# Kernel tuning notes

Hardware: AMD Instinct MI355X
Metric: run time of the kernel (lower is better)

Reference implementation:

```python
import math
import jax, jax.numpy as jnp
from jax import lax
import numpy as np

D_MODEL = 2048
BATCH = 1
SEQ = 8192
DEPTH = 4

BRANCH_WIDTH = 1024
N_BRANCH = 3
DIL_PAIRS = ((128, 1), (512, 4), (2048, 16))
N_DIL_GROUPS = 3
A_HEADS = 8
A_HEAD_DIM = 128
HY_BANDS = 16
HY_EMB_DIM = 1 + 2 * HY_BANDS
HY_FFN = 64
HY_ORDER = 2
HY_SHORT = 3
HY_TARGET = 1e-2
HY_FAST_PCT = 0.3
HY_SLOW_PCT = 1.5
C_HEADS = 8
C_QK_DIM = 64
C_V_DIM = 128
Q_BLOCK = 128
N_BUCKETS = 32
REL_MAX_DIST = 1024
N_BIAS_HEADS = N_DIL_GROUPS * A_HEADS + C_HEADS
NORM_EPS = 1e-6
NEG = -1e30

A_QKV_COLS = N_DIL_GROUPS * 3 * A_HEADS * A_HEAD_DIM
B_IN_COLS = (HY_ORDER + 1) * BRANCH_WIDTH
C_QKV_COLS = 2 * 2 * C_HEADS * C_QK_DIM + C_HEADS * C_V_DIM
MERGE_COLS = N_BRANCH * D_MODEL
COL_SIZES = (A_QKV_COLS, BRANCH_WIDTH, B_IN_COLS, BRANCH_WIDTH, C_QKV_COLS, BRANCH_WIDTH, MERGE_COLS)
IN_COLS = int(sum(COL_SIZES))
SPLITS = [int(s) for s in np.cumsum(COL_SIZES)[:-1]]


def rms_norm(x, g):
    xf = x.astype(jnp.float32)
    y = xf * lax.rsqrt(jnp.mean(xf * xf, axis=-1, keepdims=True) + NORM_EPS)
    return (y * g.astype(jnp.float32)).astype(x.dtype)


def t5_bucket(rel):
    nb = N_BUCKETS // 2
    max_exact = nb // 2
    ret = (rel > 0).astype(jnp.int32) * nb
    n = jnp.abs(rel)
    nf = jnp.maximum(n, 1).astype(jnp.float32)
    large = max_exact + (jnp.log(nf / max_exact) / math.log(REL_MAX_DIST / max_exact) * (nb - max_exact)).astype(jnp.int32)
    large = jnp.minimum(large, nb - 1)
    return ret + jnp.where(n < max_exact, n, large)


def dilated_group(q, k, v, bias_tab, dil, reach):
    B, S, H, hd = q.shape
    n = S // dil
    blk = reach
    nb = -(-n // blk)
    n_pad = nb * blk

    def split_res(t):
        return t.reshape(B, n, dil, H, hd).transpose(0, 2, 3, 1, 4)

    qs, ks, vs = split_res(q), split_res(k), split_res(v)
    qb = jnp.pad(qs, ((0, 0), (0, 0), (0, 0), (0, n_pad - n), (0, 0))).reshape(B, dil, H, nb, blk, hd)

    def band(t):
        tp = jnp.pad(t, ((0, 0), (0, 0), (0, 0), (blk, n_pad - n + blk), (0, 0)))
        tb = tp.reshape(B, dil, H, nb + 2, blk, hd)
        return jnp.concatenate([tb[:, :, :, :-2], tb[:, :, :, 1:-1], tb[:, :, :, 2:]], axis=4)

    kb, vb = band(ks), band(vs)
    t_idx = jnp.arange(blk)[:, None]
    u_idx = jnp.arange(3 * blk)[None, :]
    rel = u_idx - blk - t_idx
    m_k = jnp.arange(nb)[:, None, None] * blk - blk + u_idx
    valid = (jnp.abs(rel) <= reach)[None] & (m_k >= 0) & (m_k < n)
    bias = bias_tab[t5_bucket(rel * dil)].astype(jnp.float32).transpose(2, 0, 1)
    scale = 1.0 / math.sqrt(hd)
    logits = jnp.einsum('bdhnqc,bdhnkc->bdhnqk', qb, kb, preferred_element_type=jnp.float32) * scale
    logits = jnp.where(valid[None, None, None], logits + bias[None, None, :, None], NEG)
    lse = jax.nn.logsumexp(logits, axis=-1)
    p = jnp.exp(logits - lse[..., None])
    o = jnp.einsum('bdhnqk,bdhnkc->bdhnqc', p.astype(v.dtype), vb)
    o = o.reshape(B, dil, H, n_pad, hd)[:, :, :, :n].transpose(0, 3, 1, 2, 4).reshape(B, S, H, hd)
    lse = lse.reshape(B, dil, H, n_pad)[..., :n].transpose(0, 3, 1, 2).reshape(B, S, H)
    return o, lse


def diff_attention(q, k, v, lam, bias_tab):
    B, S, H, _, dq = q.shape
    nqb = S // Q_BLOCK
    qb = q.reshape(B, nqb, Q_BLOCK, H, 2, dq).transpose(1, 0, 2, 3, 4, 5)
    kpos = jnp.arange(S)
    scale = 1.0 / math.sqrt(dq)

    def one_block(args):
        qblk, bi = args
        qpos = bi * Q_BLOCK + jnp.arange(Q_BLOCK)
        bias = bias_tab[t5_bucket(kpos[None, :] - qpos[:, None])].astype(jnp.float32).transpose(2, 0, 1)
        logits = jnp.einsum('bqhcd,bkhcd->bhcqk', qblk, k, preferred_element_type=jnp.float32) * scale
        p = jax.nn.softmax(logits + bias[None, :, None], axis=-1)
        a = p[:, :, 0] - lam * p[:, :, 1]
        return jnp.einsum('bhqk,bkhd->bqhd', a.astype(v.dtype), v)

    o = lax.map(one_block, (qb, jnp.arange(nqb)))
    return o.transpose(1, 0, 2, 3, 4).reshape(B, S, H, v.shape[-1])


def short_conv(u, w):
    C = u.shape[-1]
    pad = HY_SHORT // 2
    return lax.conv_general_dilated(u, w[:, None, :].astype(u.dtype), window_strides=(1,), padding=((pad, pad),),
                                    dimension_numbers=('NWC', 'WIO', 'NWC'), feature_group_count=C)


def hyena_filters(L, w1, b1, freq, w2, b2, w3):
    f32 = jnp.float32
    t = jnp.linspace(0.0, 1.0, L, dtype=f32)[:, None]
    w = 2.0 * math.pi * jnp.arange(L, dtype=f32)[:, None] / L
    fb = jnp.linspace(1e-4, HY_BANDS - 1, HY_BANDS, dtype=f32)[None]
    z = jnp.concatenate([t, jnp.cos(fb * w), -jnp.sin(fb * w)], axis=-1)
    freq = freq.astype(f32)
    hid = jnp.sin(freq[0] * (z @ w1.astype(f32) + b1.astype(f32)))
    hid = jnp.sin(freq[1] * (hid @ w2.astype(f32) + b2.astype(f32)))
    h = (hid @ w3.astype(f32)).reshape(L, HY_ORDER, 2, BRANCH_WIDTH)
    max_decay = math.log(HY_TARGET) / HY_FAST_PCT
    min_decay = math.log(HY_TARGET) / HY_SLOW_PCT
    deltas = jnp.linspace(min_decay, max_decay, BRANCH_WIDTH, dtype=f32)
    decay = jnp.exp(-t * jnp.abs(deltas)[None])
    return h * decay[:, None, None, :]


def fft_conv(z, h):
    L = z.shape[1]
    n = 2 * L
    Z = jnp.fft.rfft(z, n=n, axis=1)
    Hf = jnp.fft.rfft(h, n=n, axis=0)
    return jnp.fft.irfft(Z * Hf[None], n=n, axis=1)[:, :L]


def bidir_long_conv(z, h_fwd, h_bwd, skip):
    zf = z.astype(jnp.float32)
    y = fft_conv(zf, h_fwd) + jnp.flip(fft_conv(jnp.flip(zf, 1), h_bwd), 1) + skip.astype(jnp.float32) * zf
    return y.astype(z.dtype)


def setup_inputs(seed: int = 0) -> dict:
    key = jax.random.key(seed)
    ks = jax.random.split(key, 20)
    f32 = jnp.float32
    nrm = lambda k, shape, s: jax.random.normal(k, shape, f32) * s
    return {
        "x": nrm(ks[0], (BATCH, SEQ, D_MODEL), 1.0),
        "norm_g": 1.0 + nrm(ks[1], (DEPTH, D_MODEL), 0.02),
        "final_g": 1.0 + nrm(ks[2], (D_MODEL,), 0.02),
        "w_in": nrm(ks[3], (DEPTH, D_MODEL, IN_COLS), D_MODEL ** -0.5),
        "merge_b": nrm(ks[4], (DEPTH, N_BRANCH, D_MODEL), 0.02),
        "rel_bias": nrm(ks[5], (N_BUCKETS, N_BIAS_HEADS), 0.2),
        "hy_conv": nrm(ks[6], (DEPTH, HY_SHORT, B_IN_COLS), HY_SHORT ** -0.5),
        "hy_w1": nrm(ks[7], (DEPTH, HY_EMB_DIM, HY_FFN), HY_EMB_DIM ** -0.5),
        "hy_b1": nrm(ks[8], (DEPTH, HY_FFN), 0.1),
        "hy_freq": 1.0 + nrm(ks[9], (DEPTH, 2, HY_FFN), 0.05),
        "hy_w2": nrm(ks[10], (DEPTH, HY_FFN, HY_FFN), HY_FFN ** -0.5),
        "hy_b2": nrm(ks[11], (DEPTH, HY_FFN), 0.1),
        "hy_w3": nrm(ks[12], (DEPTH, HY_FFN, HY_ORDER * 2 * BRANCH_WIDTH), 0.05 * HY_FFN ** -0.5),
        "hy_skip": nrm(ks[13], (DEPTH, HY_ORDER, BRANCH_WIDTH), 0.5),
        "diff_lam": nrm(ks[14], (DEPTH, 4, C_QK_DIM), 0.1),
        "diff_g": 1.0 + nrm(ks[15], (DEPTH, C_V_DIM), 0.02),
        "w_proj": nrm(ks[16], (DEPTH, N_BRANCH, BRANCH_WIDTH, D_MODEL), BRANCH_WIDTH ** -0.5),
        "w_out": nrm(ks[17], (DEPTH, D_MODEL, D_MODEL), D_MODEL ** -0.5),
    }


def reference(x, norm_g, final_g, w_in, merge_b, rel_bias, hy_conv, hy_w1, hy_b1, hy_freq, hy_w2, hy_b2, hy_w3,
              hy_skip, diff_lam, diff_g, w_proj, w_out):
    B, S, _ = x.shape
    W = BRANCH_WIDTH
    for l in range(DEPTH):
        h = rms_norm(x, norm_g[l])
        proj = h @ w_in[l]
        a_qkv, a_gate, b_in, b_gate, c_qkv, c_gate, merge = jnp.split(proj, SPLITS, axis=-1)

        a_qkv = a_qkv.reshape(B, S, N_DIL_GROUPS, 3, A_HEADS, A_HEAD_DIM)
        outs, lses = [], []
        for g, (win, dil) in enumerate(DIL_PAIRS):
            o_g, lse_g = dilated_group(a_qkv[:, :, g, 0], a_qkv[:, :, g, 1], a_qkv[:, :, g, 2],
                                       rel_bias[:, g * A_HEADS:(g + 1) * A_HEADS], dil, win // (2 * dil))
            outs.append(o_g)
            lses.append(lse_g)
        wts = jax.nn.softmax(jnp.stack(lses), axis=0)
        a_out = jnp.einsum('gbsh,gbshd->bshd', wts, jnp.stack(outs).astype(jnp.float32)).astype(x.dtype)
        a_out = a_out.reshape(B, S, W) * jax.nn.silu(a_gate)

        u = short_conv(b_in, hy_conv[l])
        v, x1, x2 = jnp.split(u, 3, axis=-1)
        filt = hyena_filters(S, hy_w1[l], hy_b1[l], hy_freq[l], hy_w2[l], hy_b2[l], hy_w3[l])
        z = v
        for o, gate in enumerate((x1, x2)):
            z = gate * bidir_long_conv(z, filt[:, o, 0], filt[:, o, 1], hy_skip[l, o])
        b_out = z * jax.nn.silu(b_gate)

        qk_w = 2 * C_HEADS * C_QK_DIM
        cq = c_qkv[..., :qk_w].reshape(B, S, C_HEADS, 2, C_QK_DIM)
        ck = c_qkv[..., qk_w:2 * qk_w].reshape(B, S, C_HEADS, 2, C_QK_DIM)
        cv = c_qkv[..., 2 * qk_w:].reshape(B, S, C_HEADS, C_V_DIM)
        lam_init = 0.8 - 0.6 * math.exp(-0.3 * l)
        dl = diff_lam[l].astype(jnp.float32)
        lam = jnp.exp(jnp.sum(dl[0] * dl[1])) - jnp.exp(jnp.sum(dl[2] * dl[3])) + lam_init
        c_o = diff_attention(cq, ck, cv, lam, rel_bias[:, N_DIL_GROUPS * A_HEADS:])
        c_o = rms_norm(c_o, diff_g[l]) * (1.0 - lam_init)
        c_out = c_o.reshape(B, S, W) * jax.nn.silu(c_gate)

        branches = jnp.stack([a_out, b_out, c_out], axis=2)
        proj_b = jnp.einsum('bsnw,nwd->bsnd', branches, w_proj[l])
        gates = jax.nn.sigmoid(merge.reshape(B, S, N_BRANCH, D_MODEL) + merge_b[l])
        y = jnp.sum(gates * proj_b, axis=2)
        x = x + y @ w_out[l]
    return rms_norm(x, final_g)
```

## Files before the change

kernel.hip:

```cpp
#include <hip/hip_runtime.h>
#include <hip/hip_cooperative_groups.h>
#include <cstdio>
namespace cg = cooperative_groups;
#define DI __device__ __forceinline__
#define LAS __attribute__((address_space(3)))
typedef unsigned short bf16_t;
typedef short bf16x8 __attribute__((ext_vector_type(8)));
typedef short s16x4 __attribute__((ext_vector_type(4)));
typedef float f32x4 __attribute__((ext_vector_type(4)));
typedef float f32x16 __attribute__((ext_vector_type(16)));
typedef float f32x2 __attribute__((ext_vector_type(2)));
typedef float cf __attribute__((ext_vector_type(2)));
typedef __bf16 bf16x2n __attribute__((ext_vector_type(2)));
typedef unsigned u32x2 __attribute__((ext_vector_type(2)));
typedef unsigned u32x4 __attribute__((ext_vector_type(4)));

DI unsigned pk2(float lo, float hi) { f32x2 v = {lo, hi}; return __builtin_bit_cast(unsigned, __builtin_convertvector(v, bf16x2n)); }
DI float bflo(unsigned u) { return __uint_as_float(u << 16); }
DI float bfhi(unsigned u) { return __uint_as_float(u & 0xffff0000u); }
DI float silu_f(float x) { return x * __builtin_amdgcn_rcpf(1.0f + __expf(-x)); }
DI float sigm_f(float x) { return __builtin_amdgcn_rcpf(1.0f + __expf(-x)); }

DI int tidx() { int t = threadIdx.x; asm volatile("" : "+v"(t)); return t; }

// ... 40 lines not shown
constexpr int BM = 256, BK = 64, HALF = 128, HTB = HALF * BK * 2, NXCD = 8, WGM = 8;
DI int lds_byte(int r, int c) { const int st = (r >> 4) * 2 + (c >> 5), rr = r & 15, cc = c & 31, ob = rr * 64 + cc * 2; return st * 1024 + (ob ^ (((ob >> 9) & 1) << 5)); }
DI void stage_rc(int b, int& R, int& C) { const int st = b / 1024, sb = b % 1024, swz = sb ^ (((sb >> 9) & 1) << 5); R = (st >> 1) * 16 + swz / 64; C = (st & 1) * 32 + (swz % 64) / 2; }
DI int perm32(int rho) { const int n = rho >> 4, i = rho & 15; return 8 * (i >> 2) + 4 * n + (i & 3); }
struct Unit { int pm, pn; };
struct Gemm { const bf16_t* A; const bf16_t* Bt; int M, N, K; };
struct StaticOrder {
    int nM, nN, nwg, G, c;
    DI void init(int M, int N, int G_, int c_) { nM = M / BM; nN = N / BM; nwg = nM * nN; G = G_; c = c_; }
    DI bool next(int i, Unit& u) const {
        const long L = (long)i * G + c; if (L >= nwg) return false;
        int wgid = (int)L; { const int q = nwg / NXCD, r = nwg % NXCD, xcd = wgid % NXCD, off = wgid / NXCD; wgid = (xcd < r ? xcd * (q + 1) : r * (q + 1) + (xcd - r) * q) + off; }
        const int nig = WGM * nN, gid = wgid / nig, fm = gid * WGM, gsz = (nM - fm) < WGM ? (nM - fm) : WGM;
        u.pm = fm + ((wgid % nig) % gsz); u.pn = (wgid % nig) / gsz; return true;
    }
};
template <class Epi, class Sched>
DI void gemm_phase(LAS unsigned char* lds, const Gemm g, const Sched& S, const Epi& E) {
    const int tid = tidx(), wid = __builtin_amdgcn_readfirstlane(tid >> 6), lane = tid & 63, wr = wid >> 2, wc = wid & 3, fr = lane & 15, fq = lane >> 4;
    const int K = g.K, nt = K / BK;
    unsigned voffA[2], voffB[2];
#pragma unroll
    for (int i = 0; i < 2; ++i) { int R, C; stage_rc(tid * 16 + i * 8192, R, C); const int Rb = Epi::PERM ? ((R & ~31) + perm32(R & 31)) : R; voffA[i] = (unsigned)(R * K + C) * 2u; voffB[i] = (unsigned)(Rb * K + C) * 2u; }
    const size_t kstep = (size_t)(BK * 2);
    const size_t hstep = (size_t)HALF * K * 2;
    const size_t tstep = 2 * hstep;
    const unsigned ldsw = (unsigned)wid * 1024u;
    const int aoff = lds_byte(wr * 64 + fr, fq * 8), boff = lds_byte(wc * 32 + fr, fq * 8);
#define PG8_SA(b, h) (((b) * 2 + (h)) * HTB)
#define PG8_SB(b, h) ((4 + (b) * 2 + (h)) * HTB)
#define PG8_STAGE(bufoff, gbase, voff) do { _Pragma("unroll") for (int _i = 0; _i < 2; ++_i) \
        __builtin_amdgcn_global_load_lds((const unsigned*)((const char*)(gbase) + (voff)[_i]), (LAS unsigned*)(lds + (bufoff) + ldsw + _i * 8192), 16, 0, 0); } while (0)
#define PG8_LDA(dst, b, h) do { _Pragma("unroll") for (int m = 0; m < 4; ++m) _Pragma("unroll") for (int k = 0; k < 2; ++k) dst[m][k] = *(const LAS bf16x8*)(lds + PG8_SA(b, h) + aoff + m * 2048 + k * 1024); } while (0)
#define PG8_LDB(dst, b, h) do { _Pragma("unroll") for (int n = 0; n < 2; ++n) _Pragma("unroll") for (int k = 0; k < 2; ++k) dst[n][k] = *(const LAS bf16x8*)(lds + PG8_SB(b, h) + boff + n * 2048 + k * 1024); } while (0)
#define PG8_MMA(ai, bj, At, Bt) do { __builtin_amdgcn_s_setprio(1); _Pragma("unroll") for (int m = 0; m < 4; ++m) _Pragma("unroll") for (int n = 0; n < 2; ++n) _Pragma("unroll") for (int k = 0; k < 2; ++k) \
        acc[ai][bj][m][n] = __builtin_amdgcn_mfma_f32_16x16x32_bf16(Bt[n][k], At[m][k], acc[ai][bj][m][n], 0, 0, 0); __builtin_amdgcn_s_setprio(0); } while (0)
#define PG8_WAIT_V(n) asm volatile("s_waitcnt vmcnt(" #n ")" ::: "memory")
#define PG8_WAIT_L(n) asm volatile("s_waitcnt lgkmcnt(" #n ")" ::: "memory")
#define PG8_BAR __builtin_amdgcn_s_barrier()
#define PG8_SCHED __builtin_amdgcn_sched_barrier(0)
    Unit cur, nxt; int ui = 0;
    if (!S.next(0, cur)) return;
    f32x4 acc[2][2][4][2];
#pragma unroll
    for (int a = 0; a < 2; ++a)
#pragma unroll
        for (int b = 0; b < 2; ++b)
#pragma unroll
            for (int m = 0; m < 4; ++m)
#pragma unroll
                for (int n = 0; n < 2; ++n) acc[a][b][m][n] = (f32x4){0.f, 0.f, 0.f, 0.f};
    bf16x8 At[4][2], B0[2][2], B1[2][2];
    const char* cA = (const char*)g.A + (size_t)cur.pm * tstep; const char* cB = (const char*)g.Bt + (size_t)cur.pn * tstep;
    PG8_STAGE(PG8_SB(0, 0), cB, voffB); PG8_STAGE(PG8_SA(0, 0), cA, voffA); PG8_STAGE(PG8_SB(0, 1), cB + hstep, voffB); PG8_STAGE(PG8_SA(0, 1), cA + hstep, voffA);
    if (wr == 1) PG8_BAR;
    PG8_WAIT_V(4); PG8_BAR;
    PG8_STAGE(PG8_SB(1, 0), cB + kstep, voffB); PG8_STAGE(PG8_SA(1, 0), cA + kstep, voffA); PG8_STAGE(PG8_SB(1, 1), cB + hstep + kstep, voffB);
    PG8_WAIT_V(6); PG8_BAR;
    for (;;) {
        const bool has_next = S.next(ui + 1, nxt);
        const char* nA = has_next ? (const char*)g.A + (size_t)nxt.pm * tstep : cA; const char* nB = has_next ? (const char*)g.Bt + (size_t)nxt.pn * tstep : cB;
        for (int t = 0; t < nt; t += 2) {
            const bool last = (t == nt - 2);
            const char* a1 = cA + (size_t)(t + 1) * kstep;
            const char* a2 = last ? nA : cA + (size_t)(t + 2) * kstep; const char* b2 = last ? nB : cB + (size_t)(t + 2) * kstep;
            const char* a3 = a2 + kstep; const char* b3 = b2 + kstep;
            PG8_LDB(B0, 0, 0); PG8_SCHED; PG8_LDA(At, 0, 0); PG8_STAGE(PG8_SA(1, 1), a1 + hstep, voffA);
            PG8_WAIT_L(8); PG8_BAR; PG8_WAIT_L(0); PG8_MMA(0, 0, At, B0); PG8_BAR; PG8_SCHED;
            PG8_LDB(B1, 0, 1); PG8_STAGE(PG8_SB(0, 0), b2, voffB);
            PG8_BAR; PG8_WAIT_L(0); PG8_MMA(0, 1, At, B1); PG8_BAR;
            PG8_LDA(At, 0, 1); PG8_STAGE(PG8_SA(0, 0), a2, voffA);
            PG8_BAR; PG8_WAIT_L(0); PG8_MMA(1, 0, At, B0); PG8_BAR; PG8_SCHED;
            PG8_STAGE(PG8_SB(0, 1), b2 + hstep, voffB);
            PG8_WAIT_V(6); PG8_BAR; PG8_MMA(1, 1, At, B1); PG8_BAR;
            PG8_LDB(B0, 1, 0); PG8_SCHED; PG8_LDA(At, 1, 0); PG8_STAGE(PG8_SA(0, 1), a2 + hstep, voffA);
            PG8_WAIT_L(8); PG8_BAR; PG8_WAIT_L(0); PG8_MMA(0, 0, At, B0); PG8_BAR; PG8_SCHED;
            PG8_LDB(B1, 1, 1); PG8_STAGE(PG8_SB(1, 0), b3, voffB);
            PG8_BAR; PG8_WAIT_L(0); PG8_MMA(0, 1, At, B1); PG8_BAR;
            PG8_LDA(At, 1, 1); PG8_STAGE(PG8_SA(1, 0), a3, voffA);
            PG8_BAR; PG8_WAIT_L(0); PG8_MMA(1, 0, At, B0); PG8_BAR; PG8_SCHED;
            PG8_STAGE(PG8_SB(1, 1), b3 + hstep, voffB);
            PG8_WAIT_V(6); PG8_BAR; PG8_MMA(1, 1, At, B1); PG8_BAR;
        }
        E(acc, cur, wr, wc, fr, fq);
        if (!has_next) break;
#pragma unroll
        for (int a = 0; a < 2; ++a)
#pragma unroll
            for (int b = 0; b < 2; ++b)
#pragma unroll
                for (int m = 0; m < 4; ++m)
#pragma unroll
                    for (int n = 0; n < 2; ++n) acc[a][b][m][n] = (f32x4){0.f, 0.f, 0.f, 0.f};
        cur = nxt; cA = nA; cB = nB; ++ui;
    }
    PG8_WAIT_V(0);
    if (wr == 0) PG8_BAR;
    PG8_BAR;
#undef PG8_SA
#undef PG8_SB
#undef PG8_STAGE
#undef PG8_LDA
#undef PG8_LDB
#undef PG8_MMA
#undef PG8_WAIT_V
#undef PG8_WAIT_L
#undef PG8_BAR
#undef PG8_SCHED
}
}

struct EpiIn {
    static constexpr bool PERM = true;
    bf16_t* proj; bf16_t* vta; bf16_t* vtc; float* bint; LAS unsigned char* tlds;
    DI void operator()(const f32x4 (&acc)[2][2][4][2], const pg8::Unit& u, int wr, int wc, int fr, int fq) const {
        const int colt = u.pn * 256;
        int kind = 0;
        if (colt < C_AGATE) { if ((colt % 3072) >= 2048) kind = 1; }
        else if (colt >= C_BIN && colt < C_BGATE) kind = 2;
        else if (colt >= C_CQKV + 2048 && colt < C_CGATE) kind = 3;
        const int row0 = u.pm * 256 + wr * 64 + fr, col0 = colt + wc * 32 + 8 * fq;
        if (kind == 0) {
#pragma unroll
            for (int ai = 0; ai < 2; ++ai)
#pragma unroll
                for (int m = 0; m < 4; ++m) { bf16_t* rp = proj + PIDX(row0 + ai * 128 + m * 16, col0);
#pragma unroll
                    for (int bj = 0; bj < 2; ++bj) { const f32x4 a = acc[ai][bj][m][0], b = acc[ai][bj][m][1];
                        u32x4 o = {pk2(a[0], a[1]), pk2(a[2], a[3]), pk2(b[0], b[1]), pk2(b[2], b[3])}; *(u32x4*)(rp + bj * 128) = o; } }
        } else if (kind == 1 && colt >= 2 * 3072) {
            bf16_t* base = vta + (ptrdiff_t)(2 * 1024 - 2 * 3072 - 2048) * (ptrdiff_t)S;
#pragma unroll
            for (int ai = 0; ai < 2; ++ai) { const int prow = fr * (S >> 4) + ((u.pm * 256 + ai * 128 + wr * 64) >> 4);
#pragma unroll
                for (int bj = 0; bj < 2; ++bj)
#pragma unroll
                    for (int n = 0; n < 2; ++n)
#pragma unroll
                        for (int e = 0; e < 4; ++e) { u32x2 o = {pk2(acc[ai][bj][0][n][e], acc[ai][bj][1][n][e]), pk2(acc[ai][bj][2][n][e], acc[ai][bj][3][n][e])};
                            *(u32x2*)(base + (ptrdiff_t)(col0 + bj * 128 + n * 4 + e) * (ptrdiff_t)S + prow) = o; } }
        } else {
            const int lane = fr + 16 * fq, wave = wr * 4 + wc;
            LAS float* tl = (LAS float*)(tlds + wave * 2304);
            const int cl = lane >> 1, hs = lane & 1;
            const int colg = colt + wc * 32 + cl;
#pragma unroll
            for (int ai = 0; ai < 2; ++ai)
#pragma unroll
                for (int bj = 0; bj < 2; ++bj)
#pragma unroll
                    for (int m = 0; m < 4; ++m) {
                        const int rowb = u.pm * 256 + ai * 128 + wr * 64 + m * 16;
#pragma unroll
                        for (int n = 0; n < 2; ++n)
#pragma unroll
                            for (int e = 0; e < 4; ++e) tl[(8 * fq + 4 * n + e) * 17 + fr] = acc[ai][bj][m][n][e];
                        __builtin_amdgcn_wave_barrier();
                        const LAS float* tc = tl + cl * 17;
                        const int col = colg + bj * 128;
                        if (kind == 2) {
                            f32x4 o0 = {tc[8 * hs], tc[8 * hs + 1], tc[8 * hs + 2], tc[8 * hs + 3]}, o1 = {tc[8 * hs + 4], tc[8 * hs + 5], tc[8 * hs + 6], tc[8 * hs + 7]};
                            float* bp = bint + (size_t)(col - C_BIN) * S + rowb + 8 * hs;
                            *(f32x4*)bp = o0; *(f32x4*)(bp + 4) = o1;
                        } else if (kind == 3) {
                            u32x4 o = {pk2(tc[4 * hs], tc[4 * hs + 1]), pk2(tc[4 * hs + 2], tc[4 * hs + 3]), pk2(tc[8 + 4 * hs], tc[9 + 4 * hs]), pk2(tc[10 + 4 * hs], tc[11 + 4 * hs])};
                            *(u32x4*)(vtc + (size_t)(col - (C_CQKV + 2048)) * S + rowb + 8 * hs) = o;
                        } else if (colt < 3072) {
                            u32x4 o = {pk2(tc[8 * hs], tc[8 * hs + 1]), pk2(tc[8 * hs + 2], tc[8 * hs + 3]), pk2(tc[8 * hs + 4], tc[8 * hs + 5]), pk2(tc[8 * hs + 6], tc[8 * hs + 7])};
                            *(u32x4*)(vta + (size_t)(col - 2048) * S + rowb + 8 * hs) = o;
                        } else {
#pragma unroll
                            for (int k = 0; k < 2; ++k) { const int res = 2 * hs + k;
                                u32x2 o = {pk2(tc[res], tc[res + 4]), pk2(tc[res + 8], tc[res + 12])};
                                *(u32x2*)(vta + (size_t)(1024 + col - 3072 - 2048) * S + res * (S >> 2) + (rowb >> 2)) = o; }
                        }
                        __builtin_amdgcn_wave_barrier();
                    }
        }
    }
};
struct ProjOrder {
    pg8::StaticOrder so;
    DI bool next(int i, pg8::Unit& u) const { pg8::Unit b; if (!so.next(i / 3, b)) return false; const int nb = i % 3; u.pm = b.pm + 32 * nb; u.pn = b.pn + 8 * nb; return true; }
};
struct EpiProj {   static constexpr bool PERM = false;
    const bf16_t* proj; const float* mb; float* yf; bf16_t* yb;
    DI void operator()(const f32x4 (&acc)[2][2][4][2], const pg8::Unit& u, int wr, int wc, int fr, int fq) const {
        const int nb = u.pm >> 5;
        const int row0 = (u.pm & 31) * 256 + wr * 64 + fr, col0 = (u.pn & 7) * 256 + wc * 32 + 4 * fq;
        f32x4 b4[2][2];
#pragma unroll
        for (int bj = 0; bj < 2; ++bj)
#pragma unroll
            for (int n = 0; n < 2; ++n) b4[bj][n] = *(const f32x4*)(mb + nb * D + col0 + bj * 128 + n * 16);
#pragma unroll
        for (int ai = 0; ai < 2; ++ai)
#pragma unroll
            for (int mp = 0; mp < 2; ++mp) {
                u32x2 mg[2][2][2]; f32x4 yv[2][2][2];
#pragma unroll
                for (int mi = 0; mi < 2; ++mi) { const int row = row0 + ai * 128 + (2 * mp + mi) * 16;
#pragma unroll
                    for (int bj = 0; bj < 2; ++bj)
#pragma unroll
                        for (int n = 0; n < 2; ++n) { const int col = col0 + bj * 128 + n * 16;
                            mg[mi][bj][n] = *(const u32x2*)(proj + PIDX(row, C_MERGE + nb * D + col));
                            if (nb > 0) yv[mi][bj][n] = *(const f32x4*)(yf + (size_t)row * D + col); else yv[mi][bj][n] = (f32x4){0.f, 0.f, 0.f, 0.f}; } }
#pragma unroll
                for (int mi = 0; mi < 2; ++mi) { const int m = 2 * mp + mi; const int row = row0 + ai * 128 + m * 16;
#pragma unroll
                    for (int bj = 0; bj < 2; ++bj)
#pragma unroll
                        for (int n = 0; n < 2; ++n) { const int col = col0 + bj * 128 + n * 16; const f32x4 a = acc[ai][bj][m][n]; const u32x2 g2 = mg[mi][bj][n]; const f32x4 bb = b4[bj][n];
                            f32x4 v = yv[mi][bj][n];
                            v[0] += a[0] * sigm_f(bflo(g2[0]) + bb[0]); v[1] += a[1] * sigm_f(bfhi(g2[0]) + bb[1]);
                            v[2] += a[2] * sigm_f(bflo(g2[1]) + bb[2]); v[3] += a[3] * sigm_f(bfhi(g2[1]) + bb[3]);
                            if (nb < 2) *(f32x4*)(yf + (size_t)row * D + col) = v;
                            else { u32x2 o = {pk2(v[0], v[1]), pk2(v[2], v[3])}; *(u32x2*)(yb + (size_t)row * D + col) = o; } } }
            }
    }
};
struct EpiOut {   static constexpr bool PERM = false;
    const float* xold; float* xnew;
    DI void operator()(const f32x4 (&acc)[2][2][4][2], const pg8::Unit& u, int wr, int wc, int fr, int fq) const {
        const int row0 = u.pm * 256 + wr * 64 + fr, col0 = u.pn * 256 + wc * 32 + 4 * fq;
#pragma unroll
        for (int ai = 0; ai < 2; ++ai)
#pragma unroll
            for (int mp = 0; mp < 2; ++mp) {
                f32x4 xv[2][2][2];
#pragma unroll
                for (int mi = 0; mi < 2; ++mi)
#pragma unroll
                    for (int bj = 0; bj < 2; ++bj)
#pragma unroll
                        for (int n = 0; n < 2; ++n) xv[mi][bj][n] = *(const f32x4*)(xold + (size_t)(row0 + ai * 128 + (2 * mp + mi) * 16) * D + col0 + bj * 128 + n * 16);
#pragma unroll
                for (int mi = 0; mi < 2; ++mi)
#pragma unroll
                    for (int bj = 0; bj < 2; ++bj)
#pragma unroll
                        for (int n = 0; n < 2; ++n) *(f32x4*)(xnew + (size_t)(row0 + ai * 128 + (2 * mp + mi) * 16) * D + col0 + bj * 128 + n * 16) = xv[mi][bj][n] + acc[ai][bj][2 * mp + mi][n];
            }
    }
};
DI float wave_sum(float v) {
#pragma unroll
    for (int o = 1; o < 64; o <<= 1) v += __shfl_xor(v, o);
    return v;
}
typedef unsigned u32x2v __attribute__((ext_vector_type(2)));
DI float xhalf_max(float x) {
    const unsigned u = __float_as_uint(x);
    const u32x2v rr = __builtin_amdgcn_permlane32_swap(u, u, false, false);
    return fmaxf(__uint_as_float(rr[0]), __uint_as_float(rr[1]));
}
DI int crow(int reg, int h) { return (reg & 3) + 8 * (reg >> 2) + 4 * h; }
DI bf16x8 pack8(const f32x16& x, const int s) {
    u32x4 p;
    p[0] = pk2(x[8 * s + 0], x[8 * s + 1]); p[1] = pk2(x[8 * s + 2], x[8 * s + 3]);
    p[2] = pk2(x[8 * s + 4], x[8 * s + 5]); p[3] = pk2(x[8 * s + 6], x[8 * s + 7]);
    return __builtin_bit_cast(bf16x8, p);
}
#define MFMA32(a, b, c) __builtin_amdgcn_mfma_f32_32x32x16_bf16((a), (b), (c), 0, 0, 0)

DI void transpose_item(const float* Wsrc, int K, int N, bf16_t* WT, LAS float* scr, int item, int lane) {
    const int nblk = N / 64, kb = item / nblk, nb = item % nblk, k0 = 64 * kb, n0 = 64 * nb;
    const int lr = lane >> 4, lc = (lane & 15) * 4;
    f32x4 v[16];
#pragma unroll
    for (int i = 0; i < 16; ++i) v[i] = *(const f32x4*)(Wsrc + (size_t)(k0 + 4 * i + lr) * N + n0 + lc);
#pragma unroll
    for (int i = 0; i < 16; ++i) { LAS float* d = scr + (4 * i + lr) * 65 + lc; d[0] = v[i][0]; d[1] = v[i][1]; d[2] = v[i][2]; d[3] = v[i][3]; }
    __builtin_amdgcn_wave_barrier();
    const int c = lane & 7;
#pragma unroll
    for (int j = 0; j < 8; ++j) { const int n = (lane >> 3) + 8 * j; const LAS float* s = scr + (8 * c) * 65 + n;
        u32x4 o; o[0] = pk2(s[0 * 65], s[1 * 65]); o[1] = pk2(s[2 * 65], s[3 * 65]); o[2] = pk2(s[4 * 65], s[5 * 65]); o[3] = pk2(s[6 * 65], s[7 * 65]);
        *(u32x4*)(WT + (size_t)(n0 + n) * K + k0 + 8 * c) = o; }
    __builtin_amdgcn_wave_barrier();
}
DI int t5_bucket(int rel) {
    const int ret = rel > 0 ? 16 : 0; const int n = rel < 0 ? -rel : rel;
    const float nf = (float)(n > 1 ? n : 1);
    int large = 8 + (int)(logf(nf / 8.0f) / 4.852030263919617f * 8.0f);
    large = large < 15 ? large : 15;
    return ret + (n < 8 ? n : large);
}
DI void phase_prologue(const Params& p, LAS unsigned char* lds) {
    const int tid = tidx(), wave = tid >> 6, lane = tid & 63;
    const int gw = blockIdx.x * NWAVES + wave, NGW = gridDim.x * NWAVES;
    LAS float* scr = (LAS float*)(lds + wave * 16640);
    bf16_t* win_t = (bf16_t*)(p.ws + WS_WIN); bf16_t* wpr_t = (bf16_t*)(p.ws + WS_WPR); bf16_t* wout_t = (bf16_t*)(p.ws + WS_WOUT);
    constexpr int IT_IN = (D / 64) * (NIN / 64), IT_PR = (1024 / 64) * (D / 64), IT_OUT = (D / 64) * (D / 64);
    constexpr int TOT = DEPTH * IT_IN + DEPTH * 3 * IT_PR + DEPTH * IT_OUT;
    for (int it = gw; it < TOT; it += NGW) {
        int r = it;
        if (r < DEPTH * IT_IN) { const int l = r / IT_IN; transpose_item(p.in[I_WIN] + (size_t)l * D * NIN, D, NIN, win_t + (size_t)l * NIN * D, scr, r % IT_IN, lane); continue; }
        r -= DEPTH * IT_IN;
        if (r < DEPTH * 3 * IT_PR) { const int l = r / IT_PR; transpose_item(p.in[I_WPROJ] + (size_t)l * 1024 * D, 1024, D, wpr_t + (size_t)l * D * 1024, scr, r % IT_PR, lane); continue; }
        r -= DEPTH * 3 * IT_PR;
        { const int l = r / IT_OUT; transpose_item(p.in[I_WOUT] + (size_t)l * D * D, D, D, wout_t + (size_t)l * D * D, scr, r % IT_OUT, lane); }
    }
    float* bias = (float*)(p.ws + WS_BIAS);
    for (int i = blockIdx.x * NTHR + tid; i < 32 * 2049; i += gridDim.x * NTHR) {
        const int hd = i / 2049, rel = (i % 2049) - 1024;
        bias[i] = p.in[I_RELB][t5_bucket(rel) * 32 + hd] * LOG2E;
// ... 898 lines not shown
                u32x2 ov = {pk2(y0, y1), pk2(y2, y3)};
                *(u32x2*)(bout + (size_t)(t0 + ti) * 1024 + c0 + cc) = ov; } }
    }
    __syncthreads();
}

#ifndef REP_GEMMIN
#define REP_GEMMIN 1
#endif
#ifndef REP_DIFF
#define REP_DIFF 1
#endif
#ifndef REP_HYENA
#define REP_HYENA 1
#endif
#ifndef REP_MIXA
#define REP_MIXA 1
#endif
#ifndef REP_PRO
#define REP_PRO 1
#endif
#ifndef REP_SPEC
#define REP_SPEC 1
#endif
#ifndef REP_MISC
#define REP_MISC 1
#endif
#ifndef REP_PROJ
#define REP_PROJ 1
#endif
constexpr int NPH = 3 + 6 * DEPTH + 1;
typedef const Params __attribute__((address_space(4)))* ParamsK;
DI Params ldp(ParamsK pc) {
    asm volatile("" : "+s"(pc));
    Params q;
#pragma unroll
    for (int i = 0; i < 18; ++i) q.in[i] = pc->in[i];
    q.out = pc->out; q.ws = pc->ws; q.ph_lo = pc->ph_lo; q.ph_hi = pc->ph_hi;
    return q;
}
DI void run_phase(ParamsK pc, int ph, LAS unsigned char* lds) {
    if (ph == 0) { for (int rep = 0; rep < REP_PRO; ++rep) { const Params p = ldp(pc); phase_prologue(p, lds); __syncthreads(); } return; }
    if (ph == 1) { const Params p = ldp(pc); phase_tgen(p); return; }
    if (ph == 2) { for (int rep = 0; rep < REP_SPEC; ++rep) { const Params p = ldp(pc); for (int it = blockIdx.x; it < DEPTH * 2 * 256; it += gridDim.x) spectra_item(p, it, lds); } return; }
    if (ph == NPH - 1) { const Params p = ldp(pc); phase_rmsnorm((const float*)(p.ws + WS_X), p.in[I_FINALG], nullptr, p.out); return; }
    const int l = (ph - 3) / 6, sp = (ph - 3) % 6;
    if (sp == 0) { for (int rep = 0; rep < REP_MISC; ++rep) { const Params p = ldp(pc); phase_rmsnorm((l == 0) ? p.in[I_X] : (const float*)(p.ws + WS_X), p.in[I_NORMG] + l * D, (bf16_t*)(p.ws + WS_H), nullptr); } return; }
    if (sp == 1) {
        const Params p = ldp(pc);
        pg8::Gemm g{(const bf16_t*)(p.ws + WS_H), (const bf16_t*)(p.ws + WS_WIN) + (size_t)l * NIN * D, S, NIN, D};
        pg8::StaticOrder so; so.init(S, NIN, gridDim.x, blockIdx.x);
        EpiIn e{(bf16_t*)(p.ws + WS_PROJ), (bf16_t*)(p.ws + WS_VTA), (bf16_t*)(p.ws + WS_VTC), (float*)(p.ws + WS_BINT), lds + 131072};
#pragma unroll 1
        for (int rep = 0; rep < REP_GEMMIN; ++rep) { pg8::gemm_phase(lds, g, so, e); __syncthreads(); }
        return;
    }
    if (sp == 2) {
#pragma unroll 1
        for (int it = blockIdx.x; it < 256 + 256 + 768; it += gridDim.x) {
            int l2 = l; asm volatile("" : "+s"(l2));
            const Params p = ldp(pc);
            if (it < 256) { for (int rep = 0; rep < REP_DIFF; ++rep) diffattn_item(p, l2, it, lds); }
            else if (it < 512) { for (int rep = 0; rep < REP_HYENA; ++rep) hyena_item(p, l2, it - 256, lds); }
            else {
                const int tid2 = tidx(), wi0 = (it - 512) * NWAVES, g = wi0 >> 11, h = (wi0 & 2047) >> 8;
                LAS float* tb = (LAS float*)lds;
                __syncthreads();
                if (tid2 < 192) { const int rel = tid2 - 95; float v = 0.f;
                    if (rel >= -64 && rel <= 64) v = ((const float*)(p.ws + WS_BIAS))[(g * 8 + h) * 2049 + min(max(rel << (2 * g), -1024), 1024) + 1024];
                    tb[tid2] = v; }
                __syncthreads();
                for (int rep = 0; rep < REP_MIXA; ++rep) mixA_wave_item(p, wi0 + (tid2 >> 6), tid2 & 63, tb);
            }
        }
        return;
    }
    if (sp == 3) { for (int rep = 0; rep < REP_MISC; ++rep) { const Params p = ldp(pc); phase_post(p, lds); } return; }
    if (sp == 4) {
#pragma unroll 1
        for (int rep = 0; rep < REP_PROJ; ++rep) {
            const Params p = ldp(pc);
            pg8::Gemm g{(const bf16_t*)(p.ws + WS_BR), (const bf16_t*)(p.ws + WS_WPR) + (size_t)(l * 3) * D * 1024, 3 * S, 3 * D, 1024};
            ProjOrder po; po.so.init(S, D, gridDim.x, blockIdx.x);
            EpiProj e{(const bf16_t*)(p.ws + WS_PROJ), p.in[I_MERGEB] + (size_t)l * 3 * D, (float*)(p.ws + WS_YF), (bf16_t*)(p.ws + WS_YB)};
            pg8::gemm_phase(lds, g, po, e);
            __syncthreads();
        }
        return;
    }
    {
        const Params p = ldp(pc);
        pg8::Gemm g{(const bf16_t*)(p.ws + WS_YB), (const bf16_t*)(p.ws + WS_WOUT) + (size_t)l * D * D, S, D, D};
        pg8::StaticOrder so; so.init(S, D, gridDim.x, blockIdx.x);
        EpiOut e{(l == 0) ? p.in[I_X] : (const float*)(p.ws + WS_X), (float*)(p.ws + WS_X)};
#pragma unroll 1
        for (int rep = 0; rep < ((l == 0) ? REP_MISC : 1); ++rep) { pg8::gemm_phase(lds, g, so, e); __syncthreads(); }
    }
}


#define XB_TMO      128
#define XB_XCNT(j)  (256  + 64 * (j))
#define XB_XSUB(j)  (1280 + 64 * (j))
#define XB_XGEN(j)  (2304 + 64 * (j))
#define XB_TOP      3328
#define XB_TOPGEN   3392
#define XCD_BAR_WORDS 3456
#define XB_SPIN_CAP (1u << 18)
DI unsigned xb_ld(unsigned* p)              { return __hip_atomic_load(p, __ATOMIC_RELAXED, __HIP_MEMORY_SCOPE_AGENT); }
DI unsigned xb_add(unsigned* p, unsigned v) { return __hip_atomic_fetch_add(p, v, __ATOMIC_RELAXED, __HIP_MEMORY_SCOPE_AGENT); }
DI unsigned xb_xcc_id() { return (unsigned)__builtin_amdgcn_s_getreg((3 << 11) | 20) & 0xFu; }
#define XB_SPIN(cond, bar) do { unsigned _sp = 0; while (cond) { __builtin_amdgcn_s_sleep(1); \
    if ((++_sp & 255u) == 0u) { if (xb_ld(&(bar)[XB_TMO])) break; if (_sp > XB_SPIN_CAP) { atomicAdd(&(bar)[XB_TMO], 1u); break; } } } } while (0)
struct XcdBarrier { unsigned* bar; unsigned x; volatile LAS unsigned* st; };
DI XcdBarrier xcd_barrier_post(unsigned* bar, volatile LAS unsigned* st) {
    XcdBarrier b; b.bar = bar; b.x = xb_xcc_id(); b.st = st;
    if (threadIdx.x == 0) (void)xb_add(&bar[XB_XCNT(b.x)], 1u);
    return b;
}
DI void xcd_barrier_complete(unsigned* bar, unsigned x, unsigned& nloc, unsigned& nx) {
    const unsigned G = gridDim.x * gridDim.y * gridDim.z;
    unsigned sum, cnt, mine, sp = 0u;
    for (;;) {
        sum = 0u; cnt = 0u; mine = 0u;
#pragma unroll
        for (unsigned j = 0; j < 16; ++j) { const unsigned c = xb_ld(&bar[XB_XCNT(j)]); sum += c; cnt += (c > 0u) ? 1u : 0u; mine = (j == x) ? c : mine; }
        if (sum == G) break;
        __builtin_amdgcn_s_sleep(1);
        if ((++sp & 255u) == 0u) { if (xb_ld(&bar[XB_TMO])) break; if (sp > XB_SPIN_CAP) { atomicAdd(&bar[XB_TMO], 1u); break; } }
    }
    nloc = mine > 0u ? mine : 1u; nx = cnt > 0u ? cnt : 1u;
}
DI void xcd_barrier(const XcdBarrier& b) {
    asm volatile("s_waitcnt vmcnt(0)" ::: "memory");
    __syncthreads();
    if (threadIdx.x == 0) {
        unsigned* bar = b.bar;
        __builtin_amdgcn_s_waitcnt(0);
        unsigned nloc = b.st[0], nx = b.st[1];
        if (nloc == 0u) { xcd_barrier_complete(bar, b.x, nloc, nx); b.st[0] = nloc; b.st[1] = nx; }
        const unsigned old = xb_add(&bar[XB_XSUB(b.x)], 1u);
        const unsigned gen = old / nloc;
        if (old + 1u == (gen + 1u) * nloc) {
            __builtin_amdgcn_fence(__ATOMIC_RELEASE, "agent");
            asm volatile("s_waitcnt vmcnt(0)" ::: "memory");
            const unsigned og = xb_add(&bar[XB_TOP], 1u);
            const unsigned tg = og / nx;
            if (og + 1u == (tg + 1u) * nx) xb_add(&bar[XB_TOPGEN], 1u);
            else XB_SPIN(xb_ld(&bar[XB_TOPGEN]) == tg, bar);
            __builtin_amdgcn_fence(__ATOMIC_ACQUIRE, "agent");
            xb_add(&bar[XB_XGEN(b.x)], 1u);
            asm volatile("s_waitcnt vmcnt(0)" ::: "memory");
        } else {
            XB_SPIN(xb_ld(&bar[XB_XGEN(b.x)]) == gen, bar);
            __builtin_amdgcn_fence(__ATOMIC_ACQUIRE, "agent");
            asm volatile("s_waitcnt vmcnt(0)" ::: "memory");
        }
    }
    __syncthreads();
}

__global__ void __launch_bounds__(512, 2) mega_kernel(Params p) {
#if defined(__HIP_DEVICE_COMPILE__)
    extern __shared__ __attribute__((aligned(16))) unsigned char shm[];
    LAS unsigned char* lds = (LAS unsigned char*)shm;
    cg::grid_group grid = cg::this_grid();
    const int ph_lo = p.ph_lo, ph_hi = p.ph_hi;
// ... 45 lines not shown
```

Measured before the change: 8.270 ms.

## Carry branch-projection accumulators across merged branches instead of fp32 partial buffer

In the branch projection GEMM, the three branch tiles for the same output tile run back to back, so the accumulators are no longer zeroed between them. Before each next branch, the accumulators are rescaled by the ratio of the current gate to the next gate. Only the last branch writes the gated bf16 sum. This removes the fp32 read and write of the partial y buffer between branches. The price is a per-element gate ratio that can overflow or lose precision when a sigmoid gate is near zero.

```diff
diff --git a/kernel.hip b/kernel.hip
--- a/kernel.hip
+++ b/kernel.hip
@@ -146,8 +146,9 @@
             PG8_STAGE(PG8_SB(1, 1), b3 + hstep, voffB);
             PG8_WAIT_V(6); PG8_BAR; PG8_MMA(1, 1, At, B1); PG8_BAR;
         }
-        E(acc, cur, wr, wc, fr, fq);
+        const bool keep = E(acc, cur, wr, wc, fr, fq);
         if (!has_next) break;
+        if (!keep)
 #pragma unroll
         for (int a = 0; a < 2; ++a)
 #pragma unroll
@@ -177,7 +178,8 @@
 struct EpiIn {
     static constexpr bool PERM = true;
     bf16_t* proj; bf16_t* vta; bf16_t* vtc; float* bint; LAS unsigned char* tlds;
-    DI void operator()(const f32x4 (&acc)[2][2][4][2], const pg8::Unit& u, int wr, int wc, int fr, int fq) const {
+    DI bool operator()(const f32x4 (&acc)[2][2][4][2], const pg8::Unit& u, int wr, int wc, int fr, int fq) const { store(acc, u, wr, wc, fr, fq); return false; }
+    DI void store(const f32x4 (&acc)[2][2][4][2], const pg8::Unit& u, int wr, int wc, int fr, int fq) const {
         const int colt = u.pn * 256;
         int kind = 0;
         if (colt < C_AGATE) { if ((colt % 3072) >= 2048) kind = 1; }
@@ -248,45 +250,53 @@
     DI bool next(int i, pg8::Unit& u) const { pg8::Unit b; if (!so.next(i / 3, b)) return false; const int nb = i % 3; u.pm = b.pm + 32 * nb; u.pn = b.pn + 8 * nb; return true; }
 };
 struct EpiProj {   static constexpr bool PERM = false;
-    const bf16_t* proj; const float* mb; float* yf; bf16_t* yb;
-    DI void operator()(const f32x4 (&acc)[2][2][4][2], const pg8::Unit& u, int wr, int wc, int fr, int fq) const {
-        const int nb = u.pm >> 5;
+    const bf16_t* proj; const float* mb; bf16_t* yb;
+    DI bool operator()(f32x4 (&acc)[2][2][4][2], const pg8::Unit& u, int wr, int wc, int fr, int fq) const {
+        const int nb = u.pm >> 5, nn = nb < 2 ? nb + 1 : nb;
         const int row0 = (u.pm & 31) * 256 + wr * 64 + fr, col0 = (u.pn & 7) * 256 + wc * 32 + 4 * fq;
-        f32x4 b4[2][2];
+        f32x4 bc[2][2], bn[2][2];
 #pragma unroll
         for (int bj = 0; bj < 2; ++bj)
 #pragma unroll
-            for (int n = 0; n < 2; ++n) b4[bj][n] = *(const f32x4*)(mb + nb * D + col0 + bj * 128 + n * 16);
+            for (int n = 0; n < 2; ++n) { bc[bj][n] = *(const f32x4*)(mb + nb * D + col0 + bj * 128 + n * 16); bn[bj][n] = *(const f32x4*)(mb + nn * D + col0 + bj * 128 + n * 16); }
 #pragma unroll
         for (int ai = 0; ai < 2; ++ai)
 #pragma unroll
             for (int mp = 0; mp < 2; ++mp) {
-                u32x2 mg[2][2][2]; f32x4 yv[2][2][2];
+                u32x2 gc[2][2][2], gn[2][2][2];
 #pragma unroll
                 for (int mi = 0; mi < 2; ++mi) { const int row = row0 + ai * 128 + (2 * mp + mi) * 16;
 #pragma unroll
                     for (int bj = 0; bj < 2; ++bj)
 #pragma unroll
                         for (int n = 0; n < 2; ++n) { const int col = col0 + bj * 128 + n * 16;
-                            mg[mi][bj][n] = *(const u32x2*)(proj + PIDX(row, C_MERGE + nb * D + col));
-                            if (nb > 0) yv[mi][bj][n] = *(const f32x4*)(yf + (size_t)row * D + col); else yv[mi][bj][n] = (f32x4){0.f, 0.f, 0.f, 0.f}; } }
+                            gc[mi][bj][n] = *(const u32x2*)(proj + PIDX(row, C_MERGE + nb * D + col));
+                            gn[mi][bj][n] = *(const u32x2*)(proj + PIDX(row, C_MERGE + nn * D + col)); } }
 #pragma unroll
                 for (int mi = 0; mi < 2; ++mi) { const int m = 2 * mp + mi; const int row = row0 + ai * 128 + m * 16;
 #pragma unroll
                     for (int bj = 0; bj < 2; ++bj)
 #pragma unroll
-                        for (int n = 0; n < 2; ++n) { const int col = col0 + bj * 128 + n * 16; const f32x4 a = acc[ai][bj][m][n]; const u32x2 g2 = mg[mi][bj][n]; const f32x4 bb = b4[bj][n];
-                            f32x4 v = yv[mi][bj][n];
-                            v[0] += a[0] * sigm_f(bflo(g2[0]) + bb[0]); v[1] += a[1] * sigm_f(bfhi(g2[0]) + bb[1]);
-                            v[2] += a[2] * sigm_f(bflo(g2[1]) + bb[2]); v[3] += a[3] * sigm_f(bfhi(g2[1]) + bb[3]);
-                            if (nb < 2) *(f32x4*)(yf + (size_t)row * D + col) = v;
-                            else { u32x2 o = {pk2(v[0], v[1]), pk2(v[2], v[3])}; *(u32x2*)(yb + (size_t)row * D + col) = o; } } }
+                        for (int n = 0; n < 2; ++n) { const int col = col0 + bj * 128 + n * 16;
+                            const u32x2 c2 = gc[mi][bj][n], n2 = gn[mi][bj][n]; const f32x4 cb = bc[bj][n], nbv = bn[bj][n];
+                            const float xc[4] = {bflo(c2[0]) + cb[0], bfhi(c2[0]) + cb[1], bflo(c2[1]) + cb[2], bfhi(c2[1]) + cb[3]};
+                            const float xn[4] = {bflo(n2[0]) + nbv[0], bfhi(n2[0]) + nbv[1], bflo(n2[1]) + nbv[2], bfhi(n2[1]) + nbv[3]};
+                            if (nb < 2) {
+#pragma unroll
+                                for (int e = 0; e < 4; ++e) acc[ai][bj][m][n][e] *= (1.0f + __expf(-xn[e])) * __builtin_amdgcn_rcpf(1.0f + __expf(-xc[e]));
+                            } else {
+                                const f32x4 a = acc[ai][bj][m][n];
+                                u32x2 o = {pk2(a[0] * sigm_f(xc[0]), a[1] * sigm_f(xc[1])), pk2(a[2] * sigm_f(xc[2]), a[3] * sigm_f(xc[3]))};
+                                *(u32x2*)(yb + (size_t)row * D + col) = o;
+                            } } }
             }
+        return nb < 2;
     }
 };
 struct EpiOut {   static constexpr bool PERM = false;
     const float* xold; float* xnew;
-    DI void operator()(const f32x4 (&acc)[2][2][4][2], const pg8::Unit& u, int wr, int wc, int fr, int fq) const {
+    DI bool operator()(const f32x4 (&acc)[2][2][4][2], const pg8::Unit& u, int wr, int wc, int fr, int fq) const { store(acc, u, wr, wc, fr, fq); return false; }
+    DI void store(const f32x4 (&acc)[2][2][4][2], const pg8::Unit& u, int wr, int wc, int fr, int fq) const {
         const int row0 = u.pm * 256 + wr * 64 + fr, col0 = u.pn * 256 + wc * 32 + 4 * fq;
 #pragma unroll
         for (int ai = 0; ai < 2; ++ai)
@@ -1351,7 +1361,7 @@
             const Params p = ldp(pc);
             pg8::Gemm g{(const bf16_t*)(p.ws + WS_BR), (const bf16_t*)(p.ws + WS_WPR) + (size_t)(l * 3) * D * 1024, 3 * S, 3 * D, 1024};
             ProjOrder po; po.so.init(S, D, gridDim.x, blockIdx.x);
-            EpiProj e{(const bf16_t*)(p.ws + WS_PROJ), p.in[I_MERGEB] + (size_t)l * 3 * D, (float*)(p.ws + WS_YF), (bf16_t*)(p.ws + WS_YB)};
+            EpiProj e{(const bf16_t*)(p.ws + WS_PROJ), p.in[I_MERGEB] + (size_t)l * 3 * D, (bf16_t*)(p.ws + WS_YB)};
             pg8::gemm_phase(lds, g, po, e);
             __syncthreads();
         }
```

Measured after the change: 8.230 ms. Within noise of the previous version (-0.5%).
